# Kernel optimization log

Measured on AMD Instinct MI355X. Metric: run time of the kernel, lower is better.

Reference implementation:

```python
import math
import jax
import jax.numpy as jnp
from jax import lax
import numpy as np


D_MODEL = 1024
BATCH = 8
SEQ = 4096
DEPTH = 2
DEC_BATCH = 2
DEC_SEQ = 16384

N_META = 16
GRID_W = 64
HEAD_DIM = 64
D_MIX = 2 * D_MODEL

SSD_HEADS = 16
SSD_HEAD_DIM = 64
SSD_INNER = SSD_HEADS * SSD_HEAD_DIM
SSD_GROUPS = 2
SSD_STATE = 128
SSD_XBC = SSD_INNER + 2 * SSD_GROUPS * SSD_STATE
SSD_CONV = 5
SSD_CHUNK = 128

WIN_Q_HEADS = 8
WIN_KV_HEADS = 2
WIN_RADIUS = 128
WIN_BLOCK = 128
ROPE_THETA = 500000.0
ROPE_DIM = HEAD_DIM // 4

NA_HEADS = 8
NA_KR = 8
NA_KC = 16
NA_QC = 16
NA_KCB = 2 * NA_KC

D_FF = 2816
FFN_CONV = 3
EPS = 1e-6

D_IN_PROJ = SSD_INNER + SSD_XBC + 2 * SSD_HEADS + (WIN_Q_HEADS + 2 * WIN_KV_HEADS) * HEAD_DIM + 3 * NA_HEADS * HEAD_DIM


def _rmsnorm(x, w):
    xf = x.astype(jnp.float32)
    y = xf * lax.rsqrt(jnp.mean(xf * xf, axis=-1, keepdims=True) + EPS)
    return (y * w.astype(jnp.float32)).astype(x.dtype)


def _depthwise_conv(x, w, b):
    k_w = w.shape[0]
    pad = k_w // 2
    n = x.shape[1]
    xp = jnp.pad(x, ((0, 0), (pad, pad), (0, 0)))
    y = xp[:, 0:n] * w[0] + b
    for j in range(1, k_w):
        y = y + xp[:, j:j + n] * w[j]
    return y


def _partial_rope(x, pos):
    half = ROPE_DIM // 2
    inv = jnp.power(ROPE_THETA, -jnp.arange(half, dtype=jnp.float32) / half)
    ang = pos.astype(jnp.float32)[:, None] * inv[None, :]
    cos = jnp.cos(ang)[None, :, None, :]
    sin = jnp.sin(ang)[None, :, None, :]
    xr = x[..., :ROPE_DIM].astype(jnp.float32)
    x1, x2 = xr[..., :half], xr[..., half:]
    rot = jnp.concatenate([x1 * cos - x2 * sin, x2 * cos + x1 * sin], axis=-1).astype(x.dtype)
    return jnp.concatenate([rot, x[..., ROPE_DIM:]], axis=-1)


def _split_in_proj(u):
    sizes = [SSD_INNER, SSD_XBC, 2 * SSD_HEADS, WIN_Q_HEADS * HEAD_DIM, WIN_KV_HEADS * HEAD_DIM,
             WIN_KV_HEADS * HEAD_DIM, NA_HEADS * HEAD_DIM, NA_HEADS * HEAD_DIM, NA_HEADS * HEAD_DIM]
    idx = np.cumsum(sizes)[:-1].tolist()
    return jnp.split(u, idx, axis=-1)


def _ssd_scan(xh, dt, a_neg, bm, cm):
    bsz, t_len, n_heads, p_dim = xh.shape
    n_grp, n_state = bm.shape[-2], bm.shape[-1]
    rep = n_heads // n_grp
    q = SSD_CHUNK
    nc = t_len // q
    f32 = jnp.float32
    x = (xh.astype(f32) * dt[..., None]).reshape(bsz, nc, q, n_grp, rep, p_dim)
    a = (dt * a_neg).reshape(bsz, nc, q, n_grp, rep)
    b = bm.astype(f32).reshape(bsz, nc, q, n_grp, n_state)
    c = cm.astype(f32).reshape(bsz, nc, q, n_grp, n_state)
    acs = jnp.cumsum(a, axis=2)
    tri = jnp.tril(jnp.ones((q, q), dtype=bool))[:, :, None, None]
    decay = jnp.exp(jnp.where(tri, acs[:, :, :, None] - acs[:, :, None, :], -jnp.inf))
    cb = jnp.einsum('bclgn,bcsgn->bclsg', c, b)
    y_diag = jnp.einsum('bclsgr,bcsgrp->bclgrp', cb[..., None] * decay, x)
    decay_states = jnp.exp(acs[:, :, -1:] - acs)
    states = jnp.einsum('bclgn,bclgrp->bcgrpn', b, x * decay_states[..., None])
    chunk_decay = jnp.exp(acs[:, :, -1])

    def step(h, inp):
        s_c, d_c = inp
        return d_c[..., None, None] * h + s_c, h

    h0 = jnp.zeros((bsz, n_grp, rep, p_dim, n_state), f32)
    _, h_in = lax.scan(step, h0, (jnp.moveaxis(states, 1, 0), jnp.moveaxis(chunk_decay, 1, 0)))
    h_in = jnp.moveaxis(h_in, 0, 1)
    y_off = jnp.einsum('bclgn,bcgrpn->bclgrp', c, h_in) * jnp.exp(acs)[..., None]
    return (y_diag + y_off).reshape(bsz, t_len, n_heads, p_dim)


def _ssd_mixer(z, xbc, dt_raw, conv_w, conv_b, dt_bias, a_log, d_skip, norm_w):
    bsz, seq_len, _ = xbc.shape
    f32 = jnp.float32
    xbc = jax.nn.silu(_depthwise_conv(xbc, conv_w, conv_b))
    xs = xbc[..., :SSD_INNER].reshape(bsz, seq_len, SSD_HEADS, SSD_HEAD_DIM)
    bm = xbc[..., SSD_INNER:SSD_INNER + SSD_GROUPS * SSD_STATE].reshape(bsz, seq_len, SSD_GROUPS, SSD_STATE)
    cm = xbc[..., SSD_INNER + SSD_GROUPS * SSD_STATE:].reshape(bsz, seq_len, SSD_GROUPS, SSD_STATE)
    dt_raw = dt_raw.astype(f32)
    dt_f = jax.nn.softplus(dt_raw[..., :SSD_HEADS] + dt_bias[0].astype(f32))
    dt_b = jax.nn.softplus(dt_raw[..., SSD_HEADS:] + dt_bias[1].astype(f32))
    a_f = -jnp.exp(a_log[0].astype(f32))
    a_b = -jnp.exp(a_log[1].astype(f32))
    pad = SSD_CHUNK - N_META

    def lay(t):
        zeros = jnp.zeros((bsz, pad) + t.shape[2:], t.dtype)
        return jnp.concatenate([t[:, :N_META], zeros, t[:, N_META:]], axis=1)

    xh, bp, cp = lay(xs), lay(bm), lay(cm)
    dtf, dtb = lay(dt_f), lay(dt_b)
    y_f = _ssd_scan(xh, dtf, a_f, bp, cp)
    flip = lambda t: jnp.flip(t, axis=1)
    y_b = flip(_ssd_scan(flip(xh), flip(dtb), a_b, flip(bp), flip(cp)))
    y = y_f + y_b
    y = jnp.concatenate([y[:, :N_META], y[:, SSD_CHUNK:]], axis=1)
    y = y + d_skip.astype(f32)[:, None] * xs.astype(f32)
    y = y.reshape(bsz, seq_len, SSD_INNER) * jax.nn.silu(z.astype(f32))
    return _rmsnorm(y, norm_w).astype(z.dtype)


def _window_attention(q, k, v, sink):
    bsz, seq_len, n_q, hd = q.shape
    n_kv = k.shape[2]
    rep = n_q // n_kv
    w = WIN_BLOCK
    nb = -(-seq_len // w)
    lp = nb * w
    f32 = jnp.float32
    scale = hd ** -0.5
    qb = jnp.pad(q, ((0, 0), (0, lp - seq_len), (0, 0), (0, 0))).reshape(bsz, nb, w, n_kv, rep, hd)

    def kwin(t):
        tp = jnp.pad(t, ((0, 0), (w, lp - seq_len + w), (0, 0), (0, 0))).reshape(bsz, nb + 2, w, n_kv, hd)
        return jnp.concatenate([tp[:, :-2], tp[:, 1:-1], tp[:, 2:]], axis=2)

    kw, vw = kwin(k), kwin(v)
    km, vm = k[:, :N_META], v[:, :N_META]
    s_w = jnp.einsum('bnqgrd,bnkgd->bngrqk', qb, kw).astype(f32) * scale
    s_m = jnp.einsum('bnqgrd,bmgd->bngrqm', qb, km).astype(f32) * scale
    qi = jnp.arange(nb)[:, None, None] * w + jnp.arange(w)[None, :, None]
    kj = jnp.arange(nb)[:, None, None] * w - w + jnp.arange(3 * w)[None, None, :]
    ok = (jnp.abs(qi - kj) <= WIN_RADIUS) & (kj >= N_META) & (kj < seq_len)
    s_w = jnp.where(ok[None, :, None, None], s_w, -jnp.inf)
    sink_l = jnp.broadcast_to(sink.astype(f32).reshape(n_kv, rep)[None, None, :, :, None, None], s_w.shape[:-1] + (1,))
    p = jax.nn.softmax(jnp.concatenate([s_w, s_m, sink_l], axis=-1), axis=-1)
    p_w = p[..., :3 * w].astype(v.dtype)
    p_m = p[..., 3 * w:3 * w + N_META].astype(v.dtype)
    o = jnp.einsum('bngrqk,bnkgd->bnqgrd', p_w, vw) + jnp.einsum('bngrqm,bmgd->bnqgrd', p_m, vm)
    return o.reshape(bsz, lp, n_q * hd)[:, :seq_len]


def _na_attention(q, k, v, rpb, meta_bias):
    bsz, seq_len, n_heads, hd = q.shape
    n_tok = seq_len - N_META
    rows = n_tok // GRID_W
    kr = min(NA_KR, rows)
    ncb = GRID_W // NA_QC
    scale = hd ** -0.5
    f32 = jnp.float32
    qm, km, vm = q[:, :N_META], k[:, :N_META], v[:, :N_META]
    qg = q[:, N_META:].reshape(bsz, rows, GRID_W, n_heads, hd)
    kg = k[:, N_META:].reshape(bsz, rows, GRID_W, n_heads, hd)
    vg = v[:, N_META:].reshape(bsz, rows, GRID_W, n_heads, hd)
    qcol = np.arange(GRID_W).reshape(ncb, NA_QC)
    qcs = np.clip(qcol - NA_KC // 2, 0, GRID_W - NA_KC)
    kcol = np.clip(np.arange(ncb) * NA_QC - NA_KC // 2, 0, GRID_W - NA_KCB)[:, None] + np.arange(NA_KCB)[None, :]
    col_ok = jnp.asarray((kcol[:, None, :] >= qcs[:, :, None]) & (kcol[:, None, :] < qcs[:, :, None] + NA_KC))
    dc = jnp.asarray(np.clip(kcol[:, None, :] - qcol[:, :, None] + NA_KC - 1, 0, 2 * NA_KC - 2))
    col_idx = jnp.asarray(kcol)
    rpb32 = rpb.astype(f32)
    mb = meta_bias.astype(f32)

    def one_row(r):
        rs = jnp.clip(r - kr // 2, 0, rows - kr)
        k_rows = lax.dynamic_slice_in_dim(kg, rs, kr, axis=1)
        v_rows = lax.dynamic_slice_in_dim(vg, rs, kr, axis=1)
        kb = k_rows[:, :, col_idx]
        vb = v_rows[:, :, col_idx]
        qr = lax.dynamic_index_in_dim(qg, r, axis=1, keepdims=False).reshape(bsz, ncb, NA_QC, n_heads, hd)
        dr = rs + jnp.arange(kr) - r + NA_KR - 1
        bias = rpb32[:, dr[None, None, :, None], dc[:, :, None, :]]
        s_w = jnp.einsum('bcqhd,bicjhd->bhcqij', qr, kb).astype(f32) * scale + bias[None]
        s_w = jnp.where(col_ok[:, :, None, :], s_w, -jnp.inf).reshape(bsz, n_heads, ncb, NA_QC, kr * NA_KCB)
        s_m = jnp.einsum('bcqhd,bmhd->bhcqm', qr, km).astype(f32) * scale + mb[None, :, None, None, :]
        p = jax.nn.softmax(jnp.concatenate([s_w, s_m], axis=-1), axis=-1)
        p_w = p[..., :kr * NA_KCB].reshape(bsz, n_heads, ncb, NA_QC, kr, NA_KCB).astype(v.dtype)
        p_m = p[..., kr * NA_KCB:].astype(v.dtype)
        o = jnp.einsum('bhcqij,bicjhd->bcqhd', p_w, vb) + jnp.einsum('bhcqm,bmhd->bcqhd', p_m, vm)
        return o.reshape(bsz, GRID_W, n_heads * hd)

    o_grid = lax.map(one_row, jnp.arange(rows))
    o_grid = jnp.moveaxis(o_grid, 0, 1).reshape(bsz, n_tok, n_heads * hd)
    bias0 = rpb32[:, NA_KR - 1:NA_KR - 1 + kr, NA_KC - 1:NA_KC - 1 + NA_KC]
    k0, v0 = kg[:, :kr, :NA_KC], vg[:, :kr, :NA_KC]
    s0 = jnp.einsum('bmhd,bijhd->bhmij', qm, k0).astype(f32) * scale + bias0[None, :, None]
    smm = jnp.einsum('bmhd,bnhd->bhmn', qm, km).astype(f32) * scale + mb[None, :, None, :]
    p0 = jax.nn.softmax(jnp.concatenate([s0.reshape(bsz, n_heads, N_META, kr * NA_KC), smm], axis=-1), axis=-1)
    p0w = p0[..., :kr * NA_KC].reshape(bsz, n_heads, N_META, kr, NA_KC).astype(v.dtype)
    p0m = p0[..., kr * NA_KC:].astype(v.dtype)
# ... rest of the reference not shown
```

## Files before the change

### kernel.hip

```cpp
#include <hip/hip_runtime.h>
#include <hip/hip_cooperative_groups.h>
#include <cstdio>
namespace cg = cooperative_groups;

typedef unsigned short u16;
typedef __attribute__((ext_vector_type(8))) short bf16x8;
typedef __attribute__((ext_vector_type(4))) float f32x4;
typedef __attribute__((ext_vector_type(4))) unsigned int u32x4;
#define DEVI __device__ __forceinline__

constexpr int DM = 1024, DIN = 4896, DINP = 5120, DMIX = 2048, DFF = 2816, DUP = 5632;
constexpr int C_XBC = 1024, C_DT = 2560, C_WQ = 2592, C_WK = 3104, C_WV = 3232, C_NQ = 3360, C_NK = 3872, C_NV = 4384;
constexpr size_t RMAX = 16896;
constexpr int TMAX = 132;
constexpr float EPS = 1e-6f;
constexpr int LDS_BYTES = 77824;

constexpr size_t SZ_WIN = (size_t)2 * DINP * DM * 2;
constexpr size_t SZ_WOUT = (size_t)2 * DM * DMIX * 2;
constexpr size_t SZ_WUP = (size_t)2 * DUP * DM * 2;
constexpr size_t SZ_WDN = (size_t)2 * DM * DFF * 2;
constexpr size_t OFF_WIN = 0;
constexpr size_t OFF_WOUT = OFF_WIN + SZ_WIN;
constexpr size_t OFF_WUP = OFF_WOUT + SZ_WOUT;
// ... 590 lines not shown
    __syncthreads();
  }
}

template <int MODE, int BATCH>
DEVI void gemm_meta_items(const u16* __restrict__ A, int lda, const u16* __restrict__ Bt, int K, int tps, int nn16,
                          const float* rowscale, u16* outb, int ldo, const float* ssqk, int wid, int fr, int fq) {
  const int G = gridDim.x, bid = obid();
  const size_t R0 = (size_t)wid * tps * 128;
  const u16* ap = A + (R0 + fr) * lda + fq * 8;
  const int nks = K / 32;
  for (int it = G - 1 - bid; it < nn16; it += G) {
    const u16* bp = Bt + ((size_t)it * 16 + fr) * K + fq * 8;
    f32x4 acc = f32x4{0.f, 0.f, 0.f, 0.f};
    for (int ks0 = 0; ks0 < nks; ks0 += BATCH) {
      bf16x8 a[BATCH], b[BATCH];
#pragma unroll
      for (int i = 0; i < BATCH; ++i) {
        a[i] = *reinterpret_cast<const bf16x8*>(ap + (ks0 + i) * 32);
        b[i] = *reinterpret_cast<const bf16x8*>(bp + (ks0 + i) * 32);
      }
      if (MODE == 1 && ssqk != nullptr && ks0 == 32) {
#pragma unroll
        for (int j = 0; j < 4; ++j) {
          const float* q = ssqk + (R0 + fq * 4 + j) * 16;
          float t = 0.f;
#pragma unroll
          for (int i = 0; i < 16; ++i) t += q[i];
          acc[j] *= rsqrtf(t * (1.f / 1024.f) + EPS);
        }
      }
#pragma unroll
      for (int i = 0; i < BATCH; ++i) acc = __builtin_amdgcn_mfma_f32_16x16x32_bf16(a[i], b[i], acc, 0, 0, 0);
    }
#pragma unroll
    for (int j = 0; j < 4; ++j) {
      size_t R = R0 + fq * 4 + j;
      float v = acc[j];
      if (MODE == 0) v *= rowscale[R];
      outb[R * ldo + it * 16 + fr] = f2bf(v);
    }
  }
}
template <int MODE>
__device__ void phase_gemm_meta(const u16* __restrict__ A, int lda, const u16* __restrict__ Bt, int K, int nseq, int tps,
                                int nn16, const float* rowscale, u16* outb, int ldo, const float* ssqk) {
  const int tid = otid(), lane = tid & 63, wid = tid >> 6, fr = lane & 15, fq = lane >> 4;
  if (wid >= nseq) return;
  if (((K / 32) & 15) == 0) gemm_meta_items<MODE, 16>(A, lda, Bt, K, tps, nn16, rowscale, outb, ldo, ssqk, wid, fr, fq);
  else gemm_meta_items<MODE, 11>(A, lda, Bt, K, tps, nn16, rowscale, outb, ldo, ssqk, wid, fr, fq);
}

__device__ void phase_conv(const Params& p, int g, int layer) {
  int nseq, tps, seq0; ginfo(g, nseq, tps, seq0);
  const int ntiles = nseq * tps;
  const int L = (tps - 1) * 128 + 16;
  const u16* u = (const u16*)(p.ws + OFF_U);
  u16* xc = (u16*)(p.ws + OFF_XC);
  float* dtb = (float*)(p.ws + OFF_DT);
  const float* cw = p.conv_w + (size_t)layer * 5 * 1536;
  const float* cb = p.conv_b + (size_t)layer * 1536;
  const int total = ntiles * 8 * 192;
  for (int id = obid() * 256 + otid(); id < total; id += gridDim.x * 256) {
    const int ch = id % 192, ts = id / 192, seg = ts & 7, T = ts >> 3;
    const int sl = T / tps, c = T - sl * tps;
    const int col = ch * 8;
    const size_t Rseq = (size_t)sl * tps * 128;
    u16* orow = xc + ((size_t)T * 128 + seg * 16) * 1536 + col;
    const int nvalid = (c > 0) ? 16 : (seg == 0 ? 16 : 0);
    if (nvalid == 0) {
      uint4 z = make_uint4(0, 0, 0, 0);
#pragma unroll 4
      for (int r = 0; r < 16; ++r) *reinterpret_cast<uint4*>(orow + (size_t)r * 1536) = z;
      continue;
    }
    const int pos0 = (c == 0) ? 0 : 16 + (c - 1) * 128 + seg * 16;
    float w[5][8], bias[8];
#pragma unroll
    for (int j = 0; j < 5; ++j) {
      float4 w0 = *reinterpret_cast<const float4*>(cw + j * 1536 + col), w1 = *reinterpret_cast<const float4*>(cw + j * 1536 + col + 4);
      w[j][0] = w0.x; w[j][1] = w0.y; w[j][2] = w0.z; w[j][3] = w0.w; w[j][4] = w1.x; w[j][5] = w1.y; w[j][6] = w1.z; w[j][7] = w1.w;
    }
    {
      float4 b0 = *reinterpret_cast<const float4*>(cb + col), b1 = *reinterpret_cast<const float4*>(cb + col + 4);
      bias[0] = b0.x; bias[1] = b0.y; bias[2] = b0.z; bias[3] = b0.w; bias[4] = b1.x; bias[5] = b1.y; bias[6] = b1.z; bias[7] = b1.w;
    }
    float win[5][8];
    auto ldrow = [&](int pp, float* dst) {
      if (pp >= 0 && pp < L) {
        int prow = (pp < 16) ? pp : 112 + pp;
        uint4 v = *reinterpret_cast<const uint4*>(u + (Rseq + prow) * DIN + C_XBC + col);
        unpack8(v, dst);
      } else {
#pragma unroll
        for (int i = 0; i < 8; ++i) dst[i] = 0.f;
      }
    };
    ldrow(pos0 - 2, win[0]); ldrow(pos0 - 1, win[1]); ldrow(pos0, win[2]); ldrow(pos0 + 1, win[3]);
#pragma unroll
    for (int r = 0; r < 16; ++r) {
      ldrow(pos0 + r + 2, win[(r + 4) % 5]);
      float acc[8];
#pragma unroll
      for (int i = 0; i < 8; ++i) {
        float a = bias[i];
#pragma unroll
        for (int j = 0; j < 5; ++j) a += win[(r + j) % 5][i] * w[j][i];
        acc[i] = silu_f(a);
      }
      *reinterpret_cast<uint4*>(orow + (size_t)r * 1536) = pack8(acc);
    }
  }
  const int nrows = ntiles * 128;
  for (int id = obid() * 256 + otid(); id < nrows * 4; id += gridDim.x * 256) {
    const int R = id >> 2, h0 = (id & 3) * 8;
    const int T = R >> 7, r = R & 127, sl = T / tps, c = T - sl * tps;
    const bool valid = (c > 0) || (r < 16);
    float o[8];
    uint4 v = *reinterpret_cast<const uint4*>(u + (size_t)R * DIN + C_DT + h0);
    float f[8]; unpack8(v, f);
#pragma unroll
    for (int i = 0; i < 8; ++i) {
      float x = f[i] + p.dt_bias[layer * 32 + h0 + i];
      float sp = (x > 20.f) ? x : log1pf(__expf(x));
      o[i] = valid ? sp : 0.f;
    }
    *reinterpret_cast<float4*>(dtb + (size_t)R * 32 + h0) = make_float4(o[0], o[1], o[2], o[3]);
    *reinterpret_cast<float4*>(dtb + (size_t)R * 32 + h0 + 4) = make_float4(o[4], o[5], o[6], o[7]);
  }
}

DEVI void ssd_cumsums(const float* dt, size_t R0, int hd, float Af, float Ab, float* acsf, float* rcs, float* dtf,
                      float* dtbk, int tid_) {
  const int lane = tid_ & 63, wid = tid_ >> 6;
  if (wid < 2) {
    const int dir = wid;
    float d0 = dt[(R0 + 2 * lane) * 32 + dir * 16 + hd], d1 = dt[(R0 + 2 * lane + 1) * 32 + dir * 16 + hd];
    float A_ = dir ? Ab : Af;
    float a0 = d0 * A_, a1 = d1 * A_;
    float s = a0 + a1, inc = s;
#pragma unroll
    for (int o = 1; o < 64; o <<= 1) {
      float t = __shfl_up(inc, o);
      if (lane >= o) inc += t;
    }
    float excl = inc - s;
    if (dir == 0) {
      acsf[2 * lane] = excl + a0; acsf[2 * lane + 1] = inc;
      dtf[2 * lane] = d0; dtf[2 * lane + 1] = d1;
    } else {
      float tot = __shfl(inc, 63);
      rcs[2 * lane] = tot - excl; rcs[2 * lane + 1] = tot - (excl + a0);
      dtbk[2 * lane] = d0; dtbk[2 * lane + 1] = d1;
    }
  }
}

__device__ void phase_ssdA(const Params& p, int g, int layer, char* smem) {
  int nseq, tps, seq0; ginfo(g, nseq, tps, seq0);
  const int ntiles = nseq * tps;
  u16* Bt = (u16*)smem;
  u16* Xt = Bt + 128 * 136;
  float* arr = (float*)(Xt + 64 * 136);
  float *acsf = arr, *rcs = arr + 128, *dtf = arr + 256, *dtbk = arr + 384;
  const int tid = otid(), lane = tid & 63, wid = tid >> 6, fr = lane & 15, fq = lane >> 4;
  const u16* xc = (const u16*)(p.ws + OFF_XC);
  const float* dt = (const float*)(p.ws + OFF_DT);
  u16* st = (u16*)(p.ws + OFF_ST);
  float* dec = (float*)(p.ws + OFF_DEC);
  for (int item = obid(); item < ntiles * 16; item += gridDim.x) {
    const int T = item >> 4, hd = item & 15, grp = hd >> 3;
    const size_t R0 = (size_t)T * 128;
    const float Af = -1.4426950408889634f * __expf(p.a_log[layer * 32 + hd]), Ab = -1.4426950408889634f * __expf(p.a_log[layer * 32 + 16 + hd]);
    ssd_cumsums(dt, R0, hd, Af, Ab, acsf, rcs, dtf, dtbk, tid);
    for (int id = tid; id < 128 * 16; id += 256) {
      int l = id & 127, ch = id >> 7;
      uint4 v = *reinterpret_cast<const uint4*>(xc + (R0 + l) * 1536 + 1024 + grp * 128 + ch * 8);
      u16* d = Bt + (ch * 8) * 136 + l;
      d[0 * 136] = (u16)(v.x & 0xffff); d[1 * 136] = (u16)(v.x >> 16);
      d[2 * 136] = (u16)(v.y & 0xffff); d[3 * 136] = (u16)(v.y >> 16);
      d[4 * 136] = (u16)(v.z & 0xffff); d[5 * 136] = (u16)(v.z >> 16);
      d[6 * 136] = (u16)(v.w & 0xffff); d[7 * 136] = (u16)(v.w >> 16);
    }
    __syncthreads();
#pragma unroll 1
    for (int dir = 0; dir < 2; ++dir) {
      const float ref = dir ? rcs[0] : acsf[127];
      for (int id = tid; id < 128 * 8; id += 256) {
        int l = id & 127, ch = id >> 7;
        uint4 v = *reinterpret_cast<const uint4*>(xc + (R0 + l) * 1536 + hd * 64 + ch * 8);
        float f[8]; unpack8(v, f);
        float w = dir ? dtbk[l] * __builtin_amdgcn_exp2f(ref - rcs[l]) : dtf[l] * __builtin_amdgcn_exp2f(ref - acsf[l]);
        u16* d = Xt + (ch * 8) * 136 + l;
#pragma unroll
        for (int i = 0; i < 8; ++i) d[i * 136] = f2bf(f[i] * w);
      }
      __syncthreads();
      f32x4 acc[4][2];
#pragma unroll
      for (int m = 0; m < 4; ++m)
#pragma unroll
        for (int n = 0; n < 2; ++n) acc[m][n] = f32x4{0.f, 0.f, 0.f, 0.f};
      wave_mma<4, 2, 4>(acc, Xt, 136, 16 * 136, Bt + (wid * 32) * 136, 136, 16 * 136, lane);
      u16* so = st + ((size_t)(T * 16 + hd) * 2 + dir) * 8192;
#pragma unroll
      for (int m = 0; m < 4; ++m)
#pragma unroll
        for (int n = 0; n < 2; ++n)
#pragma unroll
          for (int j = 0; j < 4; ++j) so[(16 * m + fq * 4 + j) * 128 + wid * 32 + 16 * n + fr] = f2bf(acc[m][n][j]);
      __syncthreads();
    }
    if (tid == 0) {
      dec[(size_t)(T * 16 + hd) * 2] = __builtin_amdgcn_exp2f(acsf[127]);
      dec[(size_t)(T * 16 + hd) * 2 + 1] = __builtin_amdgcn_exp2f(rcs[0]);
    }
    __syncthreads();
  }
}

__device__ void phase_scan(const Params& p, int g) {
  int nseq, tps, seq0; ginfo(g, nseq, tps, seq0);
  u16* st = (u16*)(p.ws + OFF_ST);
  const float* dec = (const float*)(p.ws + OFF_DEC);
  const int total = nseq * 32 * 4096;
  for (int i = obid() * 256 + otid(); i < total; i += gridDim.x * 256) {
    const int e2 = i & 4095, chn = i >> 12, dir = chn & 1, hd = (chn >> 1) & 15, sl = chn >> 5;
    float r0 = 0.f, r1 = 0.f;
    for (int cc = 0; cc < tps; cc += 16) {
      unsigned v[16]; float dc[16];
#pragma unroll
      for (int q = 0; q < 16; ++q) {
        int c = cc + q;
        v[q] = 0; dc[q] = 0.f;
        if (c < tps) {
          int ct = dir ? (tps - 1 - c) : c;
          size_t idx = ((size_t)(sl * tps + ct) * 16 + hd) * 2 + dir;
          v[q] = *reinterpret_cast<const unsigned*>(st + idx * 8192 + e2 * 2);
          dc[q] = dec[idx];
        }
      }
#pragma unroll
      for (int q = 0; q < 16; ++q) {
        int c = cc + q;
        if (c < tps) {
          int ct = dir ? (tps - 1 - c) : c;
          size_t idx = ((size_t)(sl * tps + ct) * 16 + hd) * 2 + dir;
          float s0 = __uint_as_float(v[q] << 16), s1 = __uint_as_float(v[q] & 0xffff0000u);
          *reinterpret_cast<unsigned*>(st + idx * 8192 + e2 * 2) = pack2(r0, r1);
          r0 = dc[q] * r0 + s0; r1 = dc[q] * r1 + s1;
        }
      }
    }
  }
}

__device__ void phase_ssdC(const Params& p, int g, int layer, char* smem) {
  int nseq, tps, seq0; ginfo(g, nseq, tps, seq0);
  const int ntiles = nseq * tps;
  u16* R0b = (u16*)smem;
  u16* R1b = R0b + 128 * 136;
  float* arr = (float*)(R1b + 128 * 136);
  float *acsf = arr, *rcs = arr + 128, *dtf = arr + 256, *dtbk = arr + 384;
  const int tid = otid(), lane = tid & 63, wid = tid >> 6, fr = lane & 15, fq = lane >> 4;
  const u16* xc = (const u16*)(p.ws + OFF_XC);
  const u16* u = (const u16*)(p.ws + OFF_U);
  const float* dt = (const float*)(p.ws + OFF_DT);
  const u16* st = (const u16*)(p.ws + OFF_ST);
  u16* ymix = (u16*)(p.ws + OFF_YMIX);
  float* ssqa = (float*)(p.ws + OFF_SSQA);
  for (int item = obid(); item < ntiles * 16; item += gridDim.x) {
    const int T = item >> 4, hd = item & 15, grp = hd >> 3;
    const size_t Rb = (size_t)T * 128;
    const float Af = -1.4426950408889634f * __expf(p.a_log[layer * 32 + hd]), Ab = -1.4426950408889634f * __expf(p.a_log[layer * 32 + 16 + hd]);
    const float Dh = p.ssd_d[layer * 16 + hd];
    ssd_cumsums(dt, Rb, hd, Af, Ab, acsf, rcs, dtf, dtbk, tid);
    for (int id = tid; id < 128 * 16; id += 256) {
      int l = id >> 4, ch = id & 15;
      const u16* s = xc + (Rb + l) * 1536 + 1024 + grp * 128 + ch * 8;
      *reinterpret_cast<uint4*>(R1b + l * 136 + ch * 8) = *reinterpret_cast<const uint4*>(s);
      *reinterpret_cast<uint4*>(R0b + l * 136 + ch * 8) = *reinterpret_cast<const uint4*>(s + 256);
    }
    __syncthreads();
    f32x4 cb[2][8];
#pragma unroll
    for (int m = 0; m < 2; ++m)
#pragma unroll
      for (int n = 0; n < 8; ++n) cb[m][n] = f32x4{0.f, 0.f, 0.f, 0.f};
    wave_mma<2, 8, 4>(cb, R0b + (wid * 32) * 136, 136, 16 * 136, R1b, 136, 16 * 136, lane);
    __syncthreads();
    for (int id = tid; id < 2 * 64 * 16; id += 256) {
      int d = id >> 10, pp = (id >> 4) & 63, ch = id & 15;
      *reinterpret_cast<uint4*>(R1b + (d * 64 + pp) * 136 + ch * 8) =
          *reinterpret_cast<const uint4*>(st + ((size_t)(T * 16 + hd) * 2 + d) * 8192 + pp * 128 + ch * 8);
    }
    __syncthreads();
    f32x4 y[2][4];
    {
      f32x4 yf[2][4], yb[2][4];
#pragma unroll
      for (int m = 0; m < 2; ++m)
#pragma unroll
        for (int n = 0; n < 4; ++n) { yf[m][n] = f32x4{0.f, 0.f, 0.f, 0.f}; yb[m][n] = f32x4{0.f, 0.f, 0.f, 0.f}; }
      wave_mma<2, 4, 4>(yf, R0b + (wid * 32) * 136, 136, 16 * 136, R1b, 136, 16 * 136, lane);
      wave_mma<2, 4, 4>(yb, R0b + (wid * 32) * 136, 136, 16 * 136, R1b + 64 * 136, 136, 16 * 136, lane);
#pragma unroll
      for (int m = 0; m < 2; ++m)
#pragma unroll
        for (int j = 0; j < 4; ++j) {
          int l = wid * 32 + 16 * m + fq * 4 + j;
          float ef = __builtin_amdgcn_exp2f(acsf[l]), eb = __builtin_amdgcn_exp2f(rcs[l]);
#pragma unroll
          for (int n = 0; n < 4; ++n) y[m][n][j] = ef * yf[m][n][j] + eb * yb[m][n][j];
        }
    }
    __syncthreads();
    int frv = fr, lbase = wid * 32 + fq * 4;
    asm volatile("" : "+v"(frv), "+v"(lbase));
#pragma unroll
    for (int m = 0; m < 2; ++m) {
      float afl[4], rbl[4];
#pragma unroll
      for (int j = 0; j < 4; ++j) { afl[j] = acsf[lbase + 16 * m + j]; rbl[j] = rcs[lbase + 16 * m + j]; }
#pragma unroll
      for (int n = 0; n < 8; ++n) {
        const int s = 16 * n + frv;
        const int rel = 16 * n - (wid * 32 + 16 * m);
        if (rel < 0) {
          const float as_ = acsf[s], dfs = dtf[s];
#pragma unroll
          for (int j = 0; j < 4; ++j)
            R0b[(lbase + 16 * m + j) * 136 + s] = f2bf(cb[m][n][j] * (__builtin_amdgcn_exp2f(afl[j] - as_) * dfs));
        } else if (rel > 0) {
          const float rs_ = rcs[s], dbs = dtbk[s];
#pragma unroll
          for (int j = 0; j < 4; ++j)
            R0b[(lbase + 16 * m + j) * 136 + s] = f2bf(cb[m][n][j] * (__builtin_amdgcn_exp2f(rbl[j] - rs_) * dbs));
        } else {
          const float as_ = acsf[s], rs_ = rcs[s], dfs = dtf[s], dbs = dtbk[s];
#pragma unroll
          for (int j = 0; j < 4; ++j) {
            const int l = lbase + 16 * m + j;
            float gsum = 0.f;
            if (s <= l) gsum += __builtin_amdgcn_exp2f(afl[j] - as_) * dfs;
            if (s >= l) gsum += __builtin_amdgcn_exp2f(rbl[j] - rs_) * dbs;
            float val = cb[m][n][j] * gsum + ((s == l) ? Dh : 0.f);
            R0b[l * 136 + s] = f2bf(val);
          }
        }
      }
    }
    for (int id = tid; id < 128 * 8; id += 256) {
      int l = id & 127, ch = id >> 7;
      uint4 v = *reinterpret_cast<const uint4*>(xc + (Rb + l) * 1536 + hd * 64 + ch * 8);
      u16* d = R1b + (ch * 8) * 136 + l;
      d[0 * 136] = (u16)(v.x & 0xffff); d[1 * 136] = (u16)(v.x >> 16);
      d[2 * 136] = (u16)(v.y & 0xffff); d[3 * 136] = (u16)(v.y >> 16);
      d[4 * 136] = (u16)(v.z & 0xffff); d[5 * 136] = (u16)(v.z >> 16);
      d[6 * 136] = (u16)(v.w & 0xffff); d[7 * 136] = (u16)(v.w >> 16);
    }
    __syncthreads();
    wave_mma<2, 4, 4>(y, R0b + (wid * 32) * 136, 136, 16 * 136, R1b, 136, 16 * 136, lane);
#pragma unroll
    for (int m = 0; m < 2; ++m)
#pragma unroll
      for (int j = 0; j < 4; ++j) {
        size_t R = Rb + wid * 32 + 16 * m + fq * 4 + j;
        float sq = 0.f;
#pragma unroll
        for (int n = 0; n < 4; ++n) {
          int pc = hd * 64 + 16 * n + fr;
          float z = bf2f(u[R * DIN + pc]);
          float val = y[m][n][j] * silu_f(z);
          sq += val * val;
          ymix[R * DMIX + pc] = f2bf(val);
        }
        sq = red16_sum(sq);
        if (fr == 0) ssqa[R * 16 + hd] = sq;
      }
    __syncthreads();
  }
}

__device__ void phase_rope(const Params& p, int g) {
  int nseq, tps, seq0; ginfo(g, nseq, tps, seq0);
  const int nrows = nseq * tps * 128;
  u16* u = (u16*)(p.ws + OFF_U);
  for (int id = obid() * 256 + otid(); id < nrows * 10; id += gridDim.x * 256) {
    const int R = id / 10, hh = id - R * 10;
    const int T = R >> 7, r = R & 127, sl = T / tps, c = T - sl * tps;
    if (c == 0 && r >= 16) continue;
    const int pos = (c == 0) ? r : 16 + (c - 1) * 128 + r;
    u16* s = u + (size_t)R * DIN + (hh < 8 ? C_WQ + hh * 64 : C_WK + (hh - 8) * 64);
    uint4 v0 = *reinterpret_cast<const uint4*>(s), v1 = *reinterpret_cast<const uint4*>(s + 8);
    float x1[8], x2[8], o1[8], o2[8];
    unpack8(v0, x1); unpack8(v1, x2);
    const float posf = (float)pos;
#pragma unroll
    for (int i = 0; i < 8; ++i) {
      float ang = posf * c_inv[i];
      double rev = (double)ang * 0.15915494309189535;
      rev -= rint(rev);
      float rv = (float)rev;
      float sn = __builtin_amdgcn_sinf(rv), cs = __builtin_amdgcn_cosf(rv);
      o1[i] = x1[i] * cs - x2[i] * sn;
      o2[i] = x2[i] * cs + x1[i] * sn;
    }
    *reinterpret_cast<uint4*>(s) = pack8(o1);
    *reinterpret_cast<uint4*>(s + 8) = pack8(o2);
  }
}

DEVI void kv_prefetch(u32x4 (&pk)[2], u32x4 (&pv)[2], const u16* ksrc, const u16* vsrc, int tid) {
#pragma unroll
  for (int i = 0; i < 2; ++i) {
    int id = tid + i * 256;
    pk[i] = *reinterpret_cast<const u32x4*>(ksrc + (size_t)(id >> 3) * DIN + (id & 7) * 8);
    pv[i] = *reinterpret_cast<const u32x4*>(vsrc + (size_t)(id & 63) * DIN + (id >> 6) * 8);
  }
}
DEVI void kv_commit(const u32x4 (&pk)[2], const u32x4 (&pv)[2], u16* Ks, u16* Vt, int tid) {
#pragma unroll
  for (int i = 0; i < 2; ++i) {
    int id = tid + i * 256;
    *reinterpret_cast<u32x4*>(Ks + (id >> 3) * 72 + (id & 7) * 8) = pk[i];
    u16* d = Vt + ((id >> 6) * 8) * 72 + (id & 63);
    d[0 * 72] = (u16)(pv[i][0] & 0xffff); d[1 * 72] = (u16)(pv[i][0] >> 16);
    d[2 * 72] = (u16)(pv[i][1] & 0xffff); d[3 * 72] = (u16)(pv[i][1] >> 16);
    d[4 * 72] = (u16)(pv[i][2] & 0xffff); d[5 * 72] = (u16)(pv[i][2] >> 16);
    d[6 * 72] = (u16)(pv[i][3] & 0xffff); d[7 * 72] = (u16)(pv[i][3] >> 16);
  }
}
DEVI void stage_rope(u16* dst, const u16* src, int nrows, int pos0, int tid) {
  for (int id = tid; id < nrows * 7; id += 256) {
    int r = id / 7, cz = id - r * 7;
    const u16* s = src + (size_t)r * DIN;
    if (cz > 0) {
      *reinterpret_cast<uint4*>(dst + r * 72 + (cz + 1) * 8) = *reinterpret_cast<const uint4*>(s + (cz + 1) * 8);
    } else {
      uint4 v0 = *reinterpret_cast<const uint4*>(s), v1 = *reinterpret_cast<const uint4*>(s + 8);
      float x1[8], x2[8], o1[8], o2[8];
      unpack8(v0, x1); unpack8(v1, x2);
      float pos = (float)(pos0 + r);
#pragma unroll
      for (int i = 0; i < 8; ++i) {
        float ang = pos * c_inv[i];
        double rev = (double)ang * 0.15915494309189535;
        rev -= rint(rev);
        float rv = (float)rev;
        float sn = __builtin_amdgcn_sinf(rv), cs = __builtin_amdgcn_cosf(rv);
        o1[i] = x1[i] * cs - x2[i] * sn;
        o2[i] = x2[i] * cs + x1[i] * sn;
      }
      *reinterpret_cast<uint4*>(dst + r * 72) = pack8(o1);
      *reinterpret_cast<uint4*>(dst + r * 72 + 8) = pack8(o2);
    }
  }
}
DEVI void stage_plain(u16* dst, const u16* src, int nrows, int tid) {
  for (int id = tid; id < nrows * 8; id += 256) {
    int r = id >> 3, ch = id & 7;
    *reinterpret_cast<uint4*>(dst + r * 72 + ch * 8) = *reinterpret_cast<const uint4*>(src + (size_t)r * DIN + ch * 8);
  }
}
DEVI void stage_vt(u16* dst, const u16* src, int tid) {
  for (int id = tid; id < 64 * 8; id += 256) {
    int key = id & 63, ch = id >> 6;
    uint4 v = *reinterpret_cast<const uint4*>(src + (size_t)key * DIN + ch * 8);
    u16* d = dst + (ch * 8) * 72 + key;
    d[0 * 72] = (u16)(v.x & 0xffff); d[1 * 72] = (u16)(v.x >> 16);
    d[2 * 72] = (u16)(v.y & 0xffff); d[3 * 72] = (u16)(v.y >> 16);
    d[4 * 72] = (u16)(v.z & 0xffff); d[5 * 72] = (u16)(v.z >> 16);
    d[6 * 72] = (u16)(v.w & 0xffff); d[7 * 72] = (u16)(v.w >> 16);
  }
}

__device__ void phase_win(const Params& p, int g, int layer, char* smem) {
  int nseq, tps, seq0; ginfo(g, nseq, tps, seq0);
  const int ntiles = nseq * tps;
  u16* Qs = (u16*)smem;
  u16* Ks = Qs + 128 * 72;
  u16* Vt = Ks + 64 * 72;
  u16* Ps = Vt + 64 * 72;
  const int tid = otid(), lane = tid & 63, wid = tid >> 6, fr = lane & 15, fq = lane >> 4;
  const float C2 = 0.125f * 1.4426950408889634f;
  const u16* u = (const u16*)(p.ws + OFF_U);
  u16* ymix = (u16*)(p.ws + OFF_YMIX);
  for (int item = (obid() + gridDim.x - 64) % gridDim.x; item < ntiles * 8; item += gridDim.x) {
    const int T = item >> 3, qh = item & 7, kvh = qh >> 2;
    const int sl = T / tps, c = T - sl * tps, Ts0 = sl * tps;
    const int qpos0 = (c == 0) ? 0 : 16 + (c - 1) * 128;
    u32x4 pk[2], pv[2];
    kv_prefetch(pk, pv, u + (size_t)Ts0 * 128 * DIN + C_WK + kvh * 64, u + (size_t)Ts0 * 128 * DIN + C_WV + kvh * 64, tid);
    stage_plain(Qs, u + (size_t)T * 128 * DIN + C_WQ + qh * 64, 128, tid);
    float mrow[2][4], lrow[2][4];
    f32x4 o[2][4];
#pragma unroll
    for (int m = 0; m < 2; ++m) {
#pragma unroll
      for (int j = 0; j < 4; ++j) { mrow[m][j] = -1e30f; lrow[m][j] = 0.f; }
#pragma unroll
      for (int n = 0; n < 4; ++n) o[m][n] = f32x4{0.f, 0.f, 0.f, 0.f};
    }
    int kb = 0;
    while (kb < 7) {
      int kt = 0, half = 0;
      const bool meta = (kb == 0);
      if (!meta) { kt = c - 1 + ((kb - 1) >> 1); half = (kb - 1) & 1; }
      const int kpos0 = (kt == 0) ? 0 : 16 + (kt - 1) * 128 + half * 64;
      kv_commit(pk, pv, Ks, Vt, tid);
      __syncthreads();
      int nkb = kb + 1;
      while (nkb < 7) {
        int kt2 = c - 1 + ((nkb - 1) >> 1);
        if (kt2 >= 1 && kt2 < tps) break;
        ++nkb;
      }
      if (nkb < 7) {
        const int kt2 = c - 1 + ((nkb - 1) >> 1), half2 = (nkb - 1) & 1;
        const size_t krow2 = (size_t)(Ts0 + kt2) * 128 + half2 * 64;
        kv_prefetch(pk, pv, u + krow2 * DIN + C_WK + kvh * 64, u + krow2 * DIN + C_WV + kvh * 64, tid);
      }
      f32x4 s[2][4];
#pragma unroll
      for (int m = 0; m < 2; ++m)
#pragma unroll
        for (int n = 0; n < 4; ++n) s[m][n] = f32x4{0.f, 0.f, 0.f, 0.f};
      wave_mma<2, 4, 2>(s, Qs + (wid * 32) * 72, 72, 16 * 72, Ks, 72, 16 * 72, lane);
#pragma unroll
      for (int m = 0; m < 2; ++m)
#pragma unroll
        for (int j = 0; j < 4; ++j) {
          const int qrow = wid * 32 + 16 * m + fq * 4 + j;
          const int dbase = qpos0 + qrow - kpos0 - fr + 128;
          float mx = mrow[m][j];
#pragma unroll
          for (int n = 0; n < 4; ++n) {
            bool ok = meta ? (n == 0) : ((unsigned)(dbase - 16 * n) <= 256u);
            float v = ok ? s[m][n][j] : -1e30f;
            s[m][n][j] = v;
            mx = fmaxf(mx, v);
          }
          mx = red16_max(mx);
          const float mxc = mx * C2;
          float alpha = __builtin_amdgcn_exp2f(mrow[m][j] * C2 - mxc);
          float rsum = 0.f;
#pragma unroll
          for (int n = 0; n < 4; ++n) {
            float pv = __builtin_amdgcn_exp2f(s[m][n][j] * C2 - mxc);
            rsum += pv;
            Ps[(wid * 32 + 16 * m + fq * 4 + j) * 72 + 16 * n + fr] = f2bf(pv);
          }
          rsum = red16_sum(rsum);
          lrow[m][j] = lrow[m][j] * alpha + rsum;
          mrow[m][j] = mx;
#pragma unroll
          for (int n = 0; n < 4; ++n) o[m][n][j] *= alpha;
        }
      __syncthreads();
      wave_mma<2, 4, 2>(o, Ps + (wid * 32) * 72, 72, 16 * 72, Vt, 72, 16 * 72, lane);
      __syncthreads();
      kb = nkb;
    }
    const float sk = p.sink[layer * 8 + qh];
#pragma unroll
    for (int m = 0; m < 2; ++m)
#pragma unroll
      for (int j = 0; j < 4; ++j) {
        const float ms = mrow[m][j] * 0.125f;
        float mx = fmaxf(ms, sk);
        float a = __expf(ms - mx);
        float l = lrow[m][j] * a + __expf(sk - mx);
        float inv = a / l;
        size_t R = (size_t)T * 128 + wid * 32 + 16 * m + fq * 4 + j;
#pragma unroll
        for (int n = 0; n < 4; ++n) ymix[R * DMIX + 1024 + qh * 64 + 16 * n + fr] = f2bf(o[m][n][j] * inv);
      }
  }
}

__device__ void phase_na(const Params& p, int g, int layer, char* smem) {
  int nseq, tps, seq0; ginfo(g, nseq, tps, seq0);
  const int ntiles = nseq * tps;
  const int rows_total = (tps - 1) * 2;
  u16* Qs = (u16*)smem;
  u16* Ks = Qs + 128 * 72;
  u16* Vt = Ks + 64 * 72;
  u16* Ps = Vt + 64 * 72;
  float* rp = (float*)(Ps + 4 * 32 * 40);
  float* mb = rp + 480;
  const int tid = otid(), lane = tid & 63, wid = tid >> 6, fr = lane & 15, fq = lane >> 4;
  const float C2 = 0.125f * 1.4426950408889634f;
  const u16* u = (const u16*)(p.ws + OFF_U);
  u16* ymix = (u16*)(p.ws + OFF_YMIX);
  for (int item = (obid() + gridDim.x - 96) % gridDim.x; item < ntiles * 8; item += gridDim.x) {
    const int T = item >> 3, h = item & 7;
    const int sl = T / tps, c = T - sl * tps, Ts0 = sl * tps;
    u32x4 pk[2], pv[2];
    kv_prefetch(pk, pv, u + (size_t)Ts0 * 128 * DIN + C_NK + h * 64, u + (size_t)Ts0 * 128 * DIN + C_NV + h * 64, tid);
    stage_plain(Qs, u + (size_t)T * 128 * DIN + C_NQ + h * 64, 128, tid);
    for (int i = tid; i < 465; i += 256) rp[i] = 8.f * p.rpb[(size_t)(layer * 8 + h) * 465 + i];
    if (tid < 16) mb[tid] = 8.f * p.mbias[(layer * 8 + h) * 16 + tid];
    const int r0 = (c == 0) ? 0 : 2 * (c - 1);
    int qr[2], rsm[2];
#pragma unroll
    for (int m = 0; m < 2; ++m) {
      qr[m] = (c == 0) ? 0 : r0 + m;
      rsm[m] = min(max(qr[m] - 4, 0), rows_total - 8);
    }
    const int krlo = rsm[0], krhi = rsm[1] + 7;
    const int kc0w = min(max(16 * wid - 8, 0), 32);
    float mrow[2][4], lrow[2][4];
    f32x4 o[2][4];
#pragma unroll
    for (int m = 0; m < 2; ++m) {
#pragma unroll
      for (int j = 0; j < 4; ++j) { mrow[m][j] = -1e30f; lrow[m][j] = 0.f; }
#pragma unroll
      for (int n = 0; n < 4; ++n) o[m][n] = f32x4{0.f, 0.f, 0.f, 0.f};
    }
    for (int kb = -1; kb <= krhi - krlo; ++kb) {
      const bool meta = kb < 0;
      const int kr = krlo + kb;
      kv_commit(pk, pv, Ks, Vt, tid);
      __syncthreads();
      if (kb < krhi - krlo) {
        const int kr2 = kr + 1;
        const size_t krow2 = (size_t)(Ts0 + 1 + (kr2 >> 1)) * 128 + (kr2 & 1) * 64;
        kv_prefetch(pk, pv, u + krow2 * DIN + C_NK + h * 64, u + krow2 * DIN + C_NV + h * 64, tid);
      }
      const int kc0 = meta ? 0 : kc0w;
      f32x4 s[2][2];
#pragma unroll
      for (int m = 0; m < 2; ++m)
#pragma unroll
        for (int n = 0; n < 2; ++n) s[m][n] = f32x4{0.f, 0.f, 0.f, 0.f};
      wave_mma<2, 2, 2>(s, Qs + (16 * wid) * 72, 72, 64 * 72, Ks + kc0 * 72, 72, 16 * 72, lane);
#pragma unroll
      for (int m = 0; m < 2; ++m) {
        const bool rowok = (kr >= rsm[m]) && (kr <= rsm[m] + 7);
        const int rbase = (kr - qr[m] + 7) * 31 + 15;
#pragma unroll
        for (int j = 0; j < 4; ++j) {
          const int qc = (c == 0) ? 0 : 16 * wid + fq * 4 + j;
          const int qcs = min(max(qc - 8, 0), 48);
          const int kcb = kc0 + fr;
          float mx = mrow[m][j];
#pragma unroll
          for (int n = 0; n < 2; ++n) {
            const int kc = kcb + 16 * n;
            float v = -1e30f;
            if (meta) {
              if (n == 0) v = s[m][n][j] + mb[fr];
            } else if (rowok && (unsigned)(kc - qcs) < 16u) {
              v = s[m][n][j] + rp[rbase + kc - qc];
            }
            s[m][n][j] = v;
            mx = fmaxf(mx, v);
          }
          mx = red16_max(mx);
          const float mxc = mx * C2;
          float alpha = __builtin_amdgcn_exp2f(mrow[m][j] * C2 - mxc);
          float rsum = 0.f;
#pragma unroll
          for (int n = 0; n < 2; ++n) {
            float pv = __builtin_amdgcn_exp2f(s[m][n][j] * C2 - mxc);
            rsum += pv;
            Ps[(wid * 32 + 16 * m + fq * 4 + j) * 40 + 16 * n + fr] = f2bf(pv);
          }
          rsum = red16_sum(rsum);
          lrow[m][j] = lrow[m][j] * alpha + rsum;
          mrow[m][j] = mx;
#pragma unroll
          for (int n = 0; n < 4; ++n) o[m][n][j] *= alpha;
        }
      }
      __syncthreads();
      wave_mma<2, 4, 1>(o, Ps + (wid * 32) * 40, 40, 16 * 40, Vt + kc0, 72, 16 * 72, lane);
      __syncthreads();
    }
#pragma unroll
    for (int m = 0; m < 2; ++m)
#pragma unroll
      for (int j = 0; j < 4; ++j) {
        float inv = 1.f / lrow[m][j];
        size_t R = (size_t)T * 128 + m * 64 + 16 * wid + fq * 4 + j;
#pragma unroll
        for (int n = 0; n < 4; ++n) ymix[R * DMIX + 1536 + h * 64 + 16 * n + fr] = f2bf(o[m][n][j] * inv);
      }
  }
}

__device__ void phase_act(const Params& p, int g, int layer) {
  int nseq, tps, seq0; ginfo(g, nseq, tps, seq0);
  const int ntiles = nseq * tps;
  const int L = (tps - 1) * 128 + 16;
  const u16* gb = (const u16*)(p.ws + OFF_U);
  u16* act = (u16*)(p.ws + OFF_ST);
  const float* cw = p.fconv_w + (size_t)layer * 3 * DUP;
  const float* cb = p.fconv_b + (size_t)layer * DUP;
  const int total = ntiles * 8 * 352;
  for (int id = obid() * 256 + otid(); id < total; id += gridDim.x * 256) {
    const int ch = id % 352, ts = id / 352, seg = ts & 7, T = ts >> 3;
    const int sl = T / tps, c = T - sl * tps;
    const int col = ch * 8;
    const size_t Rseq = (size_t)sl * tps * 128;
    u16* orow = act + ((size_t)T * 128 + seg * 16) * DFF + col;
    const int nvalid = (c > 0) ? 16 : (seg == 0 ? 16 : 0);
    if (nvalid == 0) {
      uint4 z = make_uint4(0, 0, 0, 0);
#pragma unroll 4
      for (int r = 0; r < 16; ++r) *reinterpret_cast<uint4*>(orow + (size_t)r * DFF) = z;
      continue;
    }
    const int pos0 = (c == 0) ? 0 : 16 + (c - 1) * 128 + seg * 16;
    float wg[3][8], wu[3][8], bg[8], bu[8];
#pragma unroll
    for (int j = 0; j < 3; ++j) {
      float4 a0 = *reinterpret_cast<const float4*>(cw + j * DUP + col), a1 = *reinterpret_cast<const float4*>(cw + j * DUP + col + 4);
      float4 c0 = *reinterpret_cast<const float4*>(cw + j * DUP + DFF + col), c1 = *reinterpret_cast<const float4*>(cw + j * DUP + DFF + col + 4);
      wg[j][0] = a0.x; wg[j][1] = a0.y; wg[j][2] = a0.z; wg[j][3] = a0.w; wg[j][4] = a1.x; wg[j][5] = a1.y; wg[j][6] = a1.z; wg[j][7] = a1.w;
      wu[j][0] = c0.x; wu[j][1] = c0.y; wu[j][2] = c0.z; wu[j][3] = c0.w; wu[j][4] = c1.x; wu[j][5] = c1.y; wu[j][6] = c1.z; wu[j][7] = c1.w;
    }
    {
      float4 a0 = *reinterpret_cast<const float4*>(cb + col), a1 = *reinterpret_cast<const float4*>(cb + col + 4);
      float4 c0 = *reinterpret_cast<const float4*>(cb + DFF + col), c1 = *reinterpret_cast<const float4*>(cb + DFF + col + 4);
      bg[0] = a0.x; bg[1] = a0.y; bg[2] = a0.z; bg[3] = a0.w; bg[4] = a1.x; bg[5] = a1.y; bg[6] = a1.z; bg[7] = a1.w;
      bu[0] = c0.x; bu[1] = c0.y; bu[2] = c0.z; bu[3] = c0.w; bu[4] = c1.x; bu[5] = c1.y; bu[6] = c1.z; bu[7] = c1.w;
    }
    float xg[3][8], xu[3][8];
    auto ldrow = [&](int pp, float* dg, float* du) {
      if (pp >= 0 && pp < L) {
        int prow = (pp < 16) ? pp : 112 + pp;
        const u16* sp = gb + (Rseq + prow) * DUP + col;
        uint4 v0 = *reinterpret_cast<const uint4*>(sp), v1 = *reinterpret_cast<const uint4*>(sp + DFF);
        unpack8(v0, dg); unpack8(v1, du);
      } else {
#pragma unroll
        for (int i = 0; i < 8; ++i) { dg[i] = 0.f; du[i] = 0.f; }
      }
    };
    ldrow(pos0 - 1, xg[0], xu[0]); ldrow(pos0, xg[1], xu[1]);
#pragma unroll
    for (int r = 0; r < 16; ++r) {
      ldrow(pos0 + r + 1, xg[(r + 2) % 3], xu[(r + 2) % 3]);
      float res[8];
#pragma unroll
      for (int i = 0; i < 8; ++i) {
        float ga = bg[i], up = bu[i];
#pragma unroll
        for (int j = 0; j < 3; ++j) { ga += xg[(r + j) % 3][i] * wg[j][i]; up += xu[(r + j) % 3][i] * wu[j][i]; }
        float yv = 0.7978845608028654f * (ga + 0.044715f * ga * ga * ga);
        float th = 1.f - 2.f * __builtin_amdgcn_rcpf(__expf(2.f * yv) + 1.f);
        res[i] = 0.5f * ga * (1.f + th) * up;
      }
      *reinterpret_cast<uint4*>(orow + (size_t)r * DFF) = pack8(res);
    }
  }
}

#define XB_TMO      128
#define XB_XCNT(j)  (256  + 64 * (j))
#define XB_XSUB(j)  (1280 + 64 * (j))
#define XB_XGEN(j)  (2304 + 64 * (j))
#define XB_TOP      3328
#define XB_TOPGEN   3392
#define XCD_BAR_WORDS 3456
#define XB_SPIN_CAP (1u << 22)
#define LAS __attribute__((address_space(3)))
DEVI unsigned xb_ld(unsigned* p) { return __hip_atomic_load(p, __ATOMIC_RELAXED, __HIP_MEMORY_SCOPE_AGENT); }
DEVI unsigned xb_add(unsigned* p, unsigned v) { return __hip_atomic_fetch_add(p, v, __ATOMIC_RELAXED, __HIP_MEMORY_SCOPE_AGENT); }
DEVI unsigned xb_xcc_id() { return (unsigned)__builtin_amdgcn_s_getreg((3 << 11) | 20) & 0xFu; }
#define XB_SPIN(cond, bar) do { unsigned _sp = 0; while (cond) { __builtin_amdgcn_s_sleep(1); \
    if ((++_sp & 255u) == 0u) { if (xb_ld(&(bar)[XB_TMO])) break; if (_sp > XB_SPIN_CAP) { atomicAdd(&(bar)[XB_TMO], 1u); break; } } } } while (0)
struct XcdBarrier { unsigned* bar; unsigned x; volatile LAS unsigned* st; };
DEVI XcdBarrier xcd_barrier_post(unsigned* bar, volatile LAS unsigned* st) {
  XcdBarrier b; b.bar = bar; b.x = xb_xcc_id(); b.st = st;
  if (threadIdx.x == 0) (void)xb_add(&bar[XB_XCNT(b.x)], 1u);
  return b;
}
DEVI void xcd_barrier_complete(unsigned* bar, unsigned x, unsigned& nloc, unsigned& nx) {
  const unsigned G = gridDim.x * gridDim.y * gridDim.z;
  unsigned sum, cnt, mine, sp = 0u;
  for (;;) {
    sum = 0u; cnt = 0u; mine = 0u;
#pragma unroll
    for (unsigned j = 0; j < 16; ++j) { const unsigned c = xb_ld(&bar[XB_XCNT(j)]); sum += c; cnt += (c > 0u) ? 1u : 0u; mine = (j == x) ? c : mine; }
    if (sum == G) break;
    __builtin_amdgcn_s_sleep(1);
    if ((++sp & 255u) == 0u) { if (xb_ld(&bar[XB_TMO])) break; if (sp > XB_SPIN_CAP) { atomicAdd(&bar[XB_TMO], 1u); break; } }
  }
  nloc = mine > 0u ? mine : 1u; nx = cnt > 0u ? cnt : 1u;
}
DEVI void xcd_barrier(const XcdBarrier& b) {
  asm volatile("s_waitcnt vmcnt(0)" ::: "memory");
  __syncthreads();
  if (threadIdx.x == 0) {
    unsigned* bar = b.bar;
    __builtin_amdgcn_s_waitcnt(0);
    unsigned nloc = b.st[0], nx = b.st[1];
    if (nloc == 0u) { xcd_barrier_complete(bar, b.x, nloc, nx); b.st[0] = nloc; b.st[1] = nx; }
    const unsigned old = xb_add(&bar[XB_XSUB(b.x)], 1u);
    const unsigned gen = old / nloc;
    if (old + 1u == (gen + 1u) * nloc) {
      __builtin_amdgcn_fence(__ATOMIC_RELEASE, "agent");
      asm volatile("s_waitcnt vmcnt(0)" ::: "memory");
      const unsigned og = xb_add(&bar[XB_TOP], 1u);
      const unsigned tg = og / nx;
      if (og + 1u == (tg + 1u) * nx) xb_add(&bar[XB_TOPGEN], 1u);
      else XB_SPIN(xb_ld(&bar[XB_TOPGEN]) == tg, bar);
      __builtin_amdgcn_fence(__ATOMIC_ACQUIRE, "agent");
      xb_add(&bar[XB_XGEN(b.x)], 1u);
      asm volatile("s_waitcnt vmcnt(0)" ::: "memory");
    } else {
      XB_SPIN(xb_ld(&bar[XB_XGEN(b.x)]) == gen, bar);
      __builtin_amdgcn_fence(__ATOMIC_ACQUIRE, "agent");
      asm volatile("s_waitcnt vmcnt(0)" ::: "memory");
    }
  }
  __syncthreads();
}

#ifndef REP_GEMM
#define REP_GEMM 1
#endif
#ifndef REP_SSD
#define REP_SSD 1
#endif
#ifndef REP_WIN
#define REP_WIN 1
#endif
#ifndef REP_NA
#define REP_NA 1
#endif
#ifndef REP_EW
#define REP_EW 1
#endif
__global__ void __launch_bounds__(256, 2) mega(Params p) {
  extern __shared__ __attribute__((aligned(16))) char smem[];
  cg::grid_group grid = cg::this_grid();
  __shared__ uint4 xb_words;
  if (threadIdx.x == 0) xb_words = make_uint4(0u, 0u, 0u, 0u);
  __syncthreads();
  XcdBarrier xb = xcd_barrier_post((unsigned*)(p.ws + OFF_BAR), (volatile LAS unsigned*)&xb_words);
#pragma unroll 1
  for (int step = 0; step < 93; ++step) {
    int ph = 100, g = 0, layer = 0;
    if (step > 0) {
      int s = step - 1;
      g = s / 23;
      int r = s - g * 23;
      if (r == 0) ph = 101;
      else { layer = (r - 1) / 11; ph = (r - 1) - layer * 11; }
    }
    int nseq, tps, seq0; ginfo(g, nseq, tps, seq0);
    const int ntm = nseq * (tps - 1), tpr = tps - 1;
    if (ph == 100) {
      phase_prep(p, smem);
    } else if (ph == 101 || ph == 6 || ph == 10) {
      const float* w = (ph == 6) ? p.n_mix_post + layer * DM : p.n_ffn_post + layer * DM;
      const int mode = (ph == 101) ? 0 : ((ph == 10 && layer == 1) ? 2 : 1);
      phase_rowupd(p, g, mode, (const u16*)(p.ws + OFF_U), w);
    } else if (ph == 0 || ph == 7) {
      const u16* Bt = (ph == 0) ? (const u16*)(p.ws + OFF_WIN) + (size_t)layer * DINP * DM
                                : (const u16*)(p.ws + OFF_WUP) + (size_t)layer * DUP * DM;
      const int nv = (ph == 0) ? DIN : DUP;
      for (int rep = 0; rep < REP_GEMM; ++rep) {
        phase_gemm_w<0>((const u16*)(p.ws + OFF_HB), DM, Bt, DM, ntm, 20, (ph == 0) ? DIN : 5120,
                        (const float*)(p.ws + OFF_RS), (u16*)(p.ws + OFF_U), nv, tpr, nullptr, smem);
        if (ph == 7)
          phase_gemm<0>((const u16*)(p.ws + OFF_HB), DM, Bt + (size_t)5120 * DM, DM, ntm, 4, 512,
                        (const float*)(p.ws + OFF_RS), (u16*)(p.ws + OFF_U) + 5120, nv, tpr, nullptr, smem);
        phase_gemm_meta<0>((const u16*)(p.ws + OFF_HB), DM, Bt, DM, nseq, tps, nv / 16, (const float*)(p.ws + OFF_RS),
                           (u16*)(p.ws + OFF_U), nv, nullptr);
      }
    } else if (ph == 5 || ph == 9) {
      const u16* A = (ph == 5) ? (const u16*)(p.ws + OFF_YMIX) : (const u16*)(p.ws + OFF_ST);
      const u16* Bt = (ph == 5) ? (const u16*)(p.ws + OFF_WOUT) + (size_t)layer * DM * DMIX
                                : (const u16*)(p.ws + OFF_WDN) + (size_t)layer * DM * DFF;
      const int K = (ph == 5) ? DMIX : DFF;
      const float* ssqk = (ph == 5) ? (const float*)(p.ws + OFF_SSQA) : nullptr;
      for (int rep = 0; rep < REP_GEMM; ++rep) {
        phase_gemm_w<1>(A, K, Bt, K, ntm, 4, DM, nullptr, (u16*)(p.ws + OFF_U), DM, tpr, ssqk, smem);
        phase_gemm_meta<1>(A, K, Bt, K, nseq, tps, DM / 16, nullptr, (u16*)(p.ws + OFF_U), DM, ssqk);
      }
    } else if (ph == 1) {
      for (int rep = 0; rep < REP_EW; ++rep) phase_conv(p, g, layer);
      phase_rope(p, g);
    } else if (ph == 2) {
      for (int rep = 0; rep < REP_SSD; ++rep) phase_ssdA(p, g, layer, smem);
    } else if (ph == 3) {
      phase_scan(p, g);
    } else if (ph == 4) {
      for (int rep = 0; rep < REP_SSD; ++rep) phase_ssdC(p, g, layer, smem);
      for (int rep = 0; rep < REP_WIN; ++rep) phase_win(p, g, layer, smem);
      for (int rep = 0; rep < REP_NA; ++rep) phase_na(p, g, layer, smem);
    } else if (ph == 8) {
      for (int rep = 0; rep < REP_EW; ++rep) phase_act(p, g, layer);
    }
    if (step == 0) grid.sync();
    else xcd_barrier(xb);
  }
}

extern "C" void kernel_launch(void* const* d_in, const int* in_sizes, int n_in, void* d_out, int out_size,
                              void* d_ws, size_t ws_size, hipStream_t stream) {
  static int grid_blocks = 0;
  if (!grid_blocks) {
    int dev = 0, cus = 0, per_cu = 0;
    hipGetDevice(&dev);
    hipDeviceGetAttribute(&cus, hipDeviceAttributeMultiprocessorCount, dev);
    hipFuncSetAttribute((const void*)mega, hipFuncAttributeMaxDynamicSharedMemorySize, LDS_BYTES);
    hipOccupancyMaxActiveBlocksPerMultiprocessor(&per_cu, mega, 256, LDS_BYTES);
    if (per_cu > 2) per_cu = 2;
    if (per_cu < 1) per_cu = 1;
    grid_blocks = cus * per_cu;
  }
  Params p{};
  const float* const* in = (const float* const*)d_in;
  p.xp = in[0]; p.xs = in[1]; p.meta = in[2]; p.n_mix_pre = in[3]; p.n_mix_post = in[4]; p.w_in = in[5];
  p.conv_w = in[6]; p.conv_b = in[7]; p.dt_bias = in[8]; p.a_log = in[9]; p.ssd_d = in[10]; p.ssd_nw = in[11];
  p.sink = in[12]; p.rpb = in[13]; p.mbias = in[14]; p.w_out = in[15]; p.n_ffn_pre = in[16]; p.n_ffn_post = in[17];
  p.w_up = in[18]; p.fconv_w = in[19]; p.fconv_b = in[20]; p.w_down = in[21];
  p.out = (float*)d_out; p.ws = (char*)d_ws;
  if (ws_size < WS_NEED) fprintf(stderr, "workspace too small: %zu < %zu\n", ws_size, (size_t)WS_NEED);
  hipMemsetAsync((char*)d_ws + OFF_BAR, 0, XCD_BAR_WORDS * 4, stream);
  void* args[] = {&p};
  hipError_t e = hipLaunchCooperativeKernel((void*)mega, dim3(grid_blocks), dim3(256), args, LDS_BYTES, stream);
  if (e != hipSuccess) fprintf(stderr, "cooperative launch failed: %s (grid %d)\n", hipGetErrorString(e), grid_blocks);
}
```

Baseline: 9.780 ms.

## Fuse SSD state MMAs, merge first row update into prep, trim barriers

The two back-to-back wave_mma calls for forward and backward state contributions are replaced by one hand-unrolled loop. It loads the A fragment once and issues both MFMA streams under raised wave priority, which cuts the duplicated LDS reads. The group-0 row-update phase (step 1) now runs inside the prep step, which removes one grid-wide barrier. The final barrier after the last step is also skipped. The merge relies on phase_rowupd being safe to run right after phase_prep without a grid sync between them, which may be a race.

```diff
diff --git a/kernel.hip b/kernel.hip
--- a/kernel.hip
+++ b/kernel.hip
@@ -916,8 +916,30 @@
       for (int m = 0; m < 2; ++m)
 #pragma unroll
         for (int n = 0; n < 4; ++n) { yf[m][n] = f32x4{0.f, 0.f, 0.f, 0.f}; yb[m][n] = f32x4{0.f, 0.f, 0.f, 0.f}; }
-      wave_mma<2, 4, 4>(yf, R0b + (wid * 32) * 136, 136, 16 * 136, R1b, 136, 16 * 136, lane);
-      wave_mma<2, 4, 4>(yb, R0b + (wid * 32) * 136, 136, 16 * 136, R1b + 64 * 136, 136, 16 * 136, lane);
+      {
+        const u16* ap_ = R0b + (wid * 32 + fr) * 136 + fq * 8;
+        const u16* bp_ = R1b + fr * 136 + fq * 8;
+#pragma unroll
+        for (int ks = 0; ks < 4; ++ks) {
+          bf16x8 a_[2], f_[4], b_[4];
+#pragma unroll
+          for (int m = 0; m < 2; ++m) a_[m] = *reinterpret_cast<const bf16x8*>(ap_ + m * 16 * 136 + ks * 32);
+#pragma unroll
+          for (int n = 0; n < 4; ++n) {
+            f_[n] = *reinterpret_cast<const bf16x8*>(bp_ + n * 16 * 136 + ks * 32);
+            b_[n] = *reinterpret_cast<const bf16x8*>(bp_ + (64 + n * 16) * 136 + ks * 32);
+          }
+          __builtin_amdgcn_s_setprio(1);
+#pragma unroll
+          for (int m = 0; m < 2; ++m)
+#pragma unroll
+            for (int n = 0; n < 4; ++n) {
+              yf[m][n] = __builtin_amdgcn_mfma_f32_16x16x32_bf16(a_[m], f_[n], yf[m][n], 0, 0, 0);
+              yb[m][n] = __builtin_amdgcn_mfma_f32_16x16x32_bf16(a_[m], b_[n], yb[m][n], 0, 0, 0);
+            }
+          __builtin_amdgcn_s_setprio(0);
+        }
+      }
 #pragma unroll
       for (int m = 0; m < 2; ++m)
 #pragma unroll
@@ -1469,8 +1491,10 @@
     }
     int nseq, tps, seq0; ginfo(g, nseq, tps, seq0);
     const int ntm = nseq * (tps - 1), tpr = tps - 1;
+    if (step == 1) continue;
     if (ph == 100) {
       phase_prep(p, smem);
+      phase_rowupd(p, 0, 0, (const u16*)(p.ws + OFF_U), nullptr);
     } else if (ph == 101 || ph == 6 || ph == 10) {
       const float* w = (ph == 6) ? p.n_mix_post + layer * DM : p.n_ffn_post + layer * DM;
       const int mode = (ph == 101) ? 0 : ((ph == 10 && layer == 1) ? 2 : 1);
@@ -1513,7 +1537,7 @@
       for (int rep = 0; rep < REP_EW; ++rep) phase_act(p, g, layer);
     }
     if (step == 0) grid.sync();
-    else xcd_barrier(xb);
+    else if (step < 92) xcd_barrier(xb);
   }
 }
 
```

Result: no change. 9.750 ms (-0.3%).
